# Kernel tuning notes

Hardware: AMD Instinct MI355X
Metric: run time of the kernel (lower is better)

Reference implementation:

```python
import math
import jax
import jax.numpy as jnp
from jax import lax

D_MODEL = 1024
BATCH = 4
SEQ = 4096
DEPTH = 2

GRID_W = 64
CTX_LEN = 256
EPS = 1e-6

MLA_HEADS = 8
Q_LORA = 384
KV_LORA = 256
QK_NOPE = 64
QK_ROPE = 32
V_HEAD = 64
ROPE_BASE = 10000.0
Q_BLOCK = 128
SM_SCALE = (QK_NOPE + QK_ROPE) ** -0.5

LRU_WIDTH = 512
LRU_BLOCKS = 8
LRU_BLOCK = LRU_WIDTH // LRU_BLOCKS
LRU_CONV = 4
LRU_C = 8.0

HY_WIDTH = 512
HY_ORDER = 2
HY_SHORT = 3
HY_EMB = 33
HY_HID = 64
HY_INNER = 2
HY_FAST_DECAY = 0.3
HY_SLOW_DECAY = 1.5
HY_DECAY_TARGET = 1e-2

FFN_HID = ((8 * D_MODEL + 3 * 256 - 1) // (3 * 256)) * 256

N_BRANCH = 3
MLA_IN = Q_LORA + KV_LORA + QK_ROPE
IN_SPLITS = (MLA_IN, MLA_IN + LRU_WIDTH, MLA_IN + 2 * LRU_WIDTH, MLA_IN + 2 * LRU_WIDTH + 3 * HY_WIDTH)
IN_WIDTH = IN_SPLITS[-1] + N_BRANCH * D_MODEL


F32 = jnp.float32


def rmsnorm(x, g):
    xf = x.astype(F32)
    y = xf * lax.rsqrt(jnp.mean(xf * xf, axis=-1, keepdims=True) + EPS)
    return (y * g.astype(F32)).astype(x.dtype)


def modulate(h, shift, scale):
    return h * (1 + scale) + shift


def ada_mods(cond, w, b):
    m = (jax.nn.silu(cond) @ w + b)[..., None, :]
    return jnp.split(m, 6, axis=-1)


def short_conv(u, w, b):
    k = w.shape[0]
    left = k // 2
    y = lax.conv_general_dilated(u, w[:, None, :].astype(u.dtype), window_strides=(1,),
                                 padding=[(left, k - 1 - left)],
                                 dimension_numbers=('NWC', 'WIO', 'NWC'),
                                 feature_group_count=u.shape[-1])
    return y + b


def axial_rope(x):
    n = x.shape[1]
    rows = n // GRID_W
    row = jnp.repeat(jnp.arange(rows, dtype=F32), GRID_W)
    col = jnp.tile(jnp.arange(GRID_W, dtype=F32), rows)
    seg = QK_ROPE // 2
    inv = 1.0 / (ROPE_BASE ** (jnp.arange(seg // 2, dtype=F32) * 2.0 / seg))

    def rot(xs, pos):
        ang = pos[:, None] * inv
        cos = jnp.cos(ang)[:, None, :]
        sin = jnp.sin(ang)[:, None, :]
        x1, x2 = jnp.split(xs, 2, axis=-1)
        return jnp.concatenate([x1 * cos - x2 * sin, x1 * sin + x2 * cos], axis=-1)

    out = jnp.concatenate([rot(x[..., :seg], row), rot(x[..., seg:], col)], axis=-1)
    return out.astype(x.dtype)


def mla_qkv(z, q_g, w_uq, kv_g, w_ukv, with_pos):
    b, n, _ = z.shape
    cq, ckv, kpe = jnp.split(z, [Q_LORA, Q_LORA + KV_LORA], axis=-1)
    q = (rmsnorm(cq, q_g) @ w_uq).reshape(b, n, MLA_HEADS, QK_NOPE + QK_ROPE)
    kv = (rmsnorm(ckv, kv_g) @ w_ukv).reshape(b, n, MLA_HEADS, QK_NOPE + V_HEAD)
    q_nope, q_pe = jnp.split(q, [QK_NOPE], axis=-1)
    k_nope, v = jnp.split(kv, [QK_NOPE], axis=-1)
    k_pe = kpe[:, :, None, :]
    if with_pos:
        q_pe = axial_rope(q_pe)
        k_pe = axial_rope(k_pe)
    k_pe = jnp.broadcast_to(k_pe, (b, n, MLA_HEADS, QK_ROPE))
    q = jnp.concatenate([q_nope, q_pe], axis=-1)
    k = jnp.concatenate([k_nope, k_pe], axis=-1)
    return q, k, v


def softmax_attend(q, k, v):
    s = jnp.einsum('bqhd,bkhd->bhqk', q, k).astype(F32) * SM_SCALE
    p = jax.nn.softmax(s, axis=-1).astype(v.dtype)
    return jnp.einsum('bhqk,bkhd->bqhd', p, v)


def blocked_attend(q, k, v):
    b, n, h, d = q.shape
    nb = n // Q_BLOCK
    qb = jnp.moveaxis(q.reshape(b, nb, Q_BLOCK, h, d), 1, 0)
    o = lax.map(lambda blk: softmax_attend(blk, k, v), qb)
    return jnp.moveaxis(o, 0, 1).reshape(b, n, h * v.shape[-1])


def block_diag_linear(u, w, bias):
    b, n, c = u.shape
    y = jnp.einsum('bngi,gij->bngj', u.reshape(b, n, LRU_BLOCKS, LRU_BLOCK), w)
    return y.reshape(b, n, c) + bias


def rglru_coeffs(u, w_a, b_a, w_x, b_x, lam):
    r = jax.nn.sigmoid(block_diag_linear(u, w_a, b_a).astype(F32))
    i = jax.nn.sigmoid(block_diag_linear(u, w_x, b_x).astype(F32))
    log_a = -LRU_C * r * jax.nn.softplus(-lam.astype(F32))
    a = jnp.exp(log_a)
    gain = jnp.sqrt(-jnp.expm1(2.0 * log_a))
    return a, gain * (i * u.astype(F32))


def _affine_combine(first, second):
    a1, b1 = first
    a2, b2 = second
    return a1 * a2, a2 * b1 + b2


def scan_forward(a, b, h0):
    b = b.at[:, 0].add(a[:, 0] * h0)
    return lax.associative_scan(_affine_combine, (a, b), axis=1)[1]


def scan_backward(a, b, h0):
    return jnp.flip(scan_forward(jnp.flip(a, 1), jnp.flip(b, 1), h0), 1)


def hyena_filters(n, w1, b1, w2, b2, freq, w_out):
    t = jnp.linspace(0.0, 1.0, n, dtype=F32)[:, None]
    bands = (HY_EMB - 1) // 2
    w = 2.0 * math.pi * jnp.arange(n, dtype=F32) / n
    f = jnp.linspace(1e-4, bands - 1, bands, dtype=F32)
    ang = w[:, None] * f[None, :]
    z = jnp.concatenate([t, jnp.cos(ang), -jnp.sin(ang)], axis=-1)
    fr = freq.astype(F32)
    h = jnp.sin(fr * (z @ w1.astype(F32) + b1.astype(F32)))
    for j in range(HY_INNER):
        h = jnp.sin(fr * (h @ w2[j].astype(F32) + b2[j].astype(F32)))
    h = (h @ w_out.astype(F32)).reshape(n, 2, HY_ORDER, HY_WIDTH)
    max_decay = math.log(HY_DECAY_TARGET) / HY_FAST_DECAY
    min_decay = math.log(HY_DECAY_TARGET) / HY_SLOW_DECAY
    deltas = jnp.abs(jnp.linspace(min_decay, max_decay, HY_WIDTH, dtype=F32))
    return h * jnp.exp(-t * deltas)[:, None, None, :]


def bidir_long_conv(u, h_fwd, h_bwd, skip):
    n = u.shape[1]
    k = jnp.concatenate([h_fwd[:1] + h_bwd[:1], h_fwd[1:], jnp.zeros_like(h_fwd[:1]), h_bwd[:0:-1]], axis=0)
    kf = jnp.fft.rfft(k, axis=0)
    uf = jnp.fft.rfft(u.astype(F32), n=2 * n, axis=1)
    y = jnp.fft.irfft(uf * kf[None], n=2 * n, axis=1)[:, :n]
    return y + u.astype(F32) * skip.astype(F32)


def hyena_mix(z, conv_w, conv_b, filt, skip):
    z = short_conv(z, conv_w, conv_b)
    v, x1, x2 = jnp.split(z, 3, axis=-1)
    y = x1.astype(F32) * bidir_long_conv(v, filt[:, 0, 0], filt[:, 1, 0], skip[0])
    y = x2.astype(F32) * bidir_long_conv(y, filt[:, 0, 1], filt[:, 1, 1], skip[1])
    return y.astype(z.dtype)


def merge_branches(gate_logits, ya, yb, yc, p):
    g = jax.nn.sigmoid(gate_logits.astype(F32)).astype(ya.dtype)
    ga, gb, gc = jnp.split(g, N_BRANCH, axis=-1)
    y = ga * (ya @ p['w_br_a']) + gb * (yb @ p['w_br_b']) + gc * (yc @ p['w_br_c'])
    return y @ p['w_out']


def swiglu(h, p):
    return (jax.nn.silu(h @ p['ffn_w_gate']) * (h @ p['ffn_w_up'])) @ p['ffn_w_down']


def trunk_layer(x, xc, c, c_ctx, p, ctx_out):
    sh1, sc1, g1, sh2, sc2, g2 = ada_mods(c, p['ada_w'], p['ada_b'])
    csh1, csc1, cg1, csh2, csc2, cg2 = ada_mods(c_ctx, p['ada_w'], p['ada_b'])
    z_lat = modulate(rmsnorm(x, p['norm1_g']), sh1, sc1) @ p['w_in']
    z_ctx = modulate(rmsnorm(xc, p['norm1_g']), csh1, csc1) @ p['w_in']
    mla_l, lx_l, lg_l, hy_l, gt_l = jnp.split(z_lat, IN_SPLITS, axis=-1)
    mla_c, lx_c, lg_c, hy_c, gt_c = jnp.split(z_ctx, IN_SPLITS, axis=-1)

    qc, kc, vc = mla_qkv(mla_c, p['q_norm_g'], p['w_uq'], p['kv_norm_g'], p['w_ukv'], False)
    ql, kl, vl = mla_qkv(mla_l, p['q_norm_g'], p['w_uq'], p['kv_norm_g'], p['w_ukv'], True)
    ya_l = blocked_attend(ql, jnp.concatenate([kc, kl], axis=1), jnp.concatenate([vc, vl], axis=1))

    uc = short_conv(lx_c, p['lru_conv_w'], p['lru_conv_b'])
    ul = short_conv(lx_l, p['lru_conv_w'], p['lru_conv_b'])
    fwd = (p['lru_wa'][0], p['lru_ba'][0], p['lru_wx'][0], p['lru_bx'][0], p['lru_lam'][0])
    bwd = (p['lru_wa'][1], p['lru_ba'][1], p['lru_wx'][1], p['lru_bx'][1], p['lru_lam'][1])
    h0 = jnp.zeros((xc.shape[0], LRU_WIDTH), F32)
    hcf = scan_forward(*rglru_coeffs(uc, *fwd), h0)
    hcb = scan_backward(*rglru_coeffs(uc, *bwd), h0)
    hlf = scan_forward(*rglru_coeffs(ul, *fwd), hcf[:, -1])
    hlb = scan_backward(*rglru_coeffs(ul, *bwd), hcb[:, 0])
    yb_l = (hlf + hlb).astype(lg_l.dtype) * jax.nn.gelu(lg_l)

    filt_args = (p['hy_w1'], p['hy_b1'], p['hy_w2'], p['hy_b2'], p['hy_freq'], p['hy_w_out'])
    yc_l = hyena_mix(hy_l, p['hy_conv_w'], p['hy_conv_b'], hyena_filters(x.shape[1], *filt_args), p['hy_skip'])

    x = x + g1 * merge_branches(gt_l, ya_l, yb_l, yc_l, p)
    x = x + g2 * swiglu(modulate(rmsnorm(x, p['norm2_g']), sh2, sc2), p)

    if ctx_out:
        ya_c = softmax_attend(qc, kc, vc).reshape(xc.shape[0], xc.shape[1], MLA_HEADS * V_HEAD)
        yb_c = (hcf + hcb).astype(lg_c.dtype) * jax.nn.gelu(lg_c)
        yc_c = hyena_mix(hy_c, p['hy_conv_w'], p['hy_conv_b'], hyena_filters(xc.shape[1], *filt_args), p['hy_skip'])
        xc = xc + cg1 * merge_branches(gt_c, ya_c, yb_c, yc_c, p)
        xc = xc + cg2 * swiglu(modulate(rmsnorm(xc, p['norm2_g']), csh2, csc2), p)
    return x, xc


def setup_inputs(seed: int = 0) -> dict:
    key = jax.random.key(seed)
    keys = iter(jax.random.split(key, 48))
    L, D = DEPTH, D_MODEL

    def nrm(shape, scale):
        return jax.random.normal(next(keys), shape, F32) * scale

    def gain(shape):
        return 1.0 + nrm(shape, 0.02)

    a_c = jax.random.uniform(next(keys), (L, 2, LRU_WIDTH), F32, 0.9, 0.999)
    a = a_c ** (1.0 / LRU_C)
    lam = jnp.log(a) - jnp.log1p(-a)
    return {
        'x': nrm((BATCH, SEQ, D), 1.0),
        'c': nrm((BATCH, D), 1.0),
        'ctx': nrm((BATCH, CTX_LEN, D), 1.0),
        'c_ctx': nrm((D,), 1.0),
        'ada_w': nrm((L, D, 6 * D), 0.5 * D ** -0.5),
        'ada_b': nrm((L, 6 * D), 0.02),
        'norm1_g': gain((L, D)),
        'norm2_g': gain((L, D)),
# ... rest of the reference not shown
```

## Files before the change

kernel.hip:

```cpp
#include <hip/hip_runtime.h>
#include <hip/hip_cooperative_groups.h>
#include <stdio.h>
namespace cg = cooperative_groups;

typedef unsigned short u16;
using bf16x8 = __attribute__((ext_vector_type(8))) short;
using f32x16 = __attribute__((ext_vector_type(16))) float;
using u32x4 = __attribute__((ext_vector_type(4))) unsigned;
using u32x2 = __attribute__((ext_vector_type(2))) unsigned;
using f32x2 = __attribute__((ext_vector_type(2))) float;
using f32x4 = __attribute__((ext_vector_type(4))) float;
static __device__ __forceinline__ u32x2 mk2(unsigned a, unsigned b) { u32x2 r; r.x = a; r.y = b; return r; }
static __device__ __forceinline__ f32x2 mkf2(float a, float b) { f32x2 r; r.x = a; r.y = b; return r; }
static __device__ __forceinline__ f32x4 mkf4(float a, float b, float c, float d) { f32x4 r; r.x = a; r.y = b; r.z = c; r.w = d; return r; }
#define DI __device__ __forceinline__
#define MFMA32(a, b, c) __builtin_amdgcn_mfma_f32_32x32x16_bf16((a), (b), (c), 0, 0, 0)

#define PANEL_W 4
#define REP_P0 1
#define REP_P1 1
#define REP_P2 1
#define REP_P3 1
#define REP_HY 1
#define REP_AT 1
// ... 34 lines not shown
constexpr size_t OFF_YCT = OFF_ZMLA;
constexpr size_t OFF_YC = OFF_ZHY;
constexpr size_t OFF_YM = OFF_K;
constexpr size_t W_INS = 0;
constexpr size_t W_ING = W_INS + 3328 * 1024;
constexpr size_t W_UQ = W_ING + 3072 * 1024;
constexpr size_t W_UKV = W_UQ + 768 * 384;
constexpr size_t W_BRA = W_UKV + 1024 * 256;
constexpr size_t W_BRB = W_BRA + 1024 * 512;
constexpr size_t W_BRC = W_BRB + 1024 * 512;
constexpr size_t W_OUT = W_BRC + 1024 * 512;
constexpr size_t W_LRU = W_OUT + 1024 * 1024;
constexpr size_t W_GU = 0;
constexpr size_t W_DN = W_GU + 5632 * 1024;

struct Params {
  const float *x, *c, *ctx, *c_ctx, *ada_w, *ada_b, *norm1_g, *norm2_g, *w_in, *q_norm_g, *w_uq, *kv_norm_g, *w_ukv,
      *lru_conv_w, *lru_conv_b, *lru_wa, *lru_ba, *lru_wx, *lru_bx, *lru_lam, *hy_conv_w, *hy_conv_b, *hy_w1, *hy_b1,
      *hy_w2, *hy_b2, *hy_freq, *hy_w_out, *hy_skip, *w_br_a, *w_br_b, *w_br_c, *w_out, *ffn_w_gate, *ffn_w_up,
      *ffn_w_down, *final_norm_g;
  float* out;
  char* ws;
};

typedef const Params __attribute__((address_space(4)))* KP;
static __device__ __forceinline__ KP lp(KP q) { asm volatile("" : "+s"(q)); return q; }
DI int tidx() { int t = __builtin_amdgcn_workitem_id_x(); asm volatile("" : "+v"(t)); return t; }
typedef __bf16 hwbf2 __attribute__((ext_vector_type(2)));
DI u16 f2bf(float x) { return __builtin_bit_cast(u16, (__bf16)x); }
DI float bf2f(u16 v) { return __uint_as_float(((unsigned)v) << 16); }
DI unsigned pack2(float lo, float hi) { f32x2 v; v.x = lo; v.y = hi; return __builtin_bit_cast(unsigned, __builtin_convertvector(v, hwbf2)); }
DI int crow(int r, int hh) { return (r & 3) + 8 * (r >> 2) + 4 * hh; }
DI float sigmoidf_(float x) { return __builtin_amdgcn_rcpf(1.f + __expf(-x)); }
DI float gelu_tanh(float x) {
  float u = 0.7978845608028654f * (x + 0.044715f * x * x * x);
  const float th = 1.f - 2.f * __builtin_amdgcn_rcpf(__expf(2.f * u) + 1.f);
  return 0.5f * x * (1.f + th);
}
DI float wave_sum(float v) {
#pragma unroll
  for (int o = 32; o > 0; o >>= 1) v += __shfl_xor(v, o);
  return v;
}
DI void zero_acc(f32x16& a) {
#pragma unroll
  for (int i = 0; i < 16; ++i) a[i] = 0.f;
}
DI void rowinfo(int row, int& b, int& t, int& isctx) {
  if (row < MLAT) { b = row >> 12; t = row & 4095; isctx = 0; }
  else { int rr = row - MLAT; b = rr >> 8; t = rr & 255; isctx = 1; }
}


#define XB_TMO      128
#define XB_XCNT(j)  (256  + 64 * (j))
#define XB_XSUB(j)  (1280 + 64 * (j))
#define XB_XGEN(j)  (2304 + 64 * (j))
#define XB_TOP      3328
#define XB_TOPGEN   3392
#define XCD_BAR_WORDS 3456
#define XB_SPIN_CAP (1u << 18)
#define LAS __attribute__((address_space(3)))
DI unsigned xb_ld(unsigned* p) { return __hip_atomic_load(p, __ATOMIC_RELAXED, __HIP_MEMORY_SCOPE_AGENT); }
DI unsigned xb_add(unsigned* p, unsigned v) { return __hip_atomic_fetch_add(p, v, __ATOMIC_RELAXED, __HIP_MEMORY_SCOPE_AGENT); }
DI unsigned xb_xcc_id() { return (unsigned)__builtin_amdgcn_s_getreg((3 << 11) | 20) & 0xFu; }
#define XB_SPIN(cond, bar) do { unsigned _sp = 0; while (cond) { __builtin_amdgcn_s_sleep(1); \
    if ((++_sp & 255u) == 0u) { if (xb_ld(&(bar)[XB_TMO])) break; if (_sp > XB_SPIN_CAP) { atomicAdd(&(bar)[XB_TMO], 1u); break; } } } } while (0)
struct XcdBarrier { unsigned* bar; unsigned x; volatile LAS unsigned* st; };
DI XcdBarrier xcd_barrier_post(unsigned* bar, volatile LAS unsigned* st) {
  XcdBarrier b; b.bar = bar; b.x = xb_xcc_id(); b.st = st;
  if (__builtin_amdgcn_workitem_id_x() == 0) (void)xb_add(&bar[XB_XCNT(b.x)], 1u);
  return b;
}
DI void xcd_barrier_complete(unsigned* bar, unsigned x, unsigned& nloc, unsigned& nx) {
  const unsigned G = gridDim.x * gridDim.y * gridDim.z;
  unsigned sum, cnt, mine, sp = 0u;
  for (;;) {
    sum = 0u; cnt = 0u; mine = 0u;
#pragma unroll
    for (unsigned j = 0; j < 16; ++j) { const unsigned c = xb_ld(&bar[XB_XCNT(j)]); sum += c; cnt += (c > 0u) ? 1u : 0u; mine = (j == x) ? c : mine; }
    if (sum == G) break;
    __builtin_amdgcn_s_sleep(1);
    if ((++sp & 255u) == 0u) { if (xb_ld(&bar[XB_TMO])) break; if (sp > XB_SPIN_CAP) { atomicAdd(&bar[XB_TMO], 1u); break; } }
  }
  nloc = mine > 0u ? mine : 1u; nx = cnt > 0u ? cnt : 1u;
}
DI void xcd_barrier(const XcdBarrier& b) {
  asm volatile("s_waitcnt vmcnt(0)" ::: "memory");
  __syncthreads();
  if (__builtin_amdgcn_workitem_id_x() == 0) {
    unsigned* bar = b.bar;
    __builtin_amdgcn_s_waitcnt(0);
    unsigned nloc = b.st[0], nx = b.st[1];
    if (nloc == 0u) { xcd_barrier_complete(bar, b.x, nloc, nx); b.st[0] = nloc; b.st[1] = nx; }
    const unsigned old = xb_add(&bar[XB_XSUB(b.x)], 1u);
    const unsigned gen = old / nloc;
    if (old + 1u == (gen + 1u) * nloc) {
      __builtin_amdgcn_fence(__ATOMIC_RELEASE, "agent");
      asm volatile("s_waitcnt vmcnt(0)" ::: "memory");
      const unsigned og = xb_add(&bar[XB_TOP], 1u);
      const unsigned tg = og / nx;
      if (og + 1u == (tg + 1u) * nx) xb_add(&bar[XB_TOPGEN], 1u);
      else XB_SPIN(xb_ld(&bar[XB_TOPGEN]) == tg, bar);
      __builtin_amdgcn_fence(__ATOMIC_ACQUIRE, "agent");
      xb_add(&bar[XB_XGEN(b.x)], 1u);
      asm volatile("s_waitcnt vmcnt(0)" ::: "memory");
// ... 359 lines not shown
  }
}

DI void norm_rows(KP p, int l, int which, int u, const float* xlat, const float* xctx) {
  const int lane = tidx() & 63, w = tidx() >> 6;
  const int row = u * 4 + w;
  int b, t, isctx;
  rowinfo(row, b, t, isctx);
  const float* xr = isctx ? (xctx + (size_t)(row - MLAT) * 1024) : (xlat + (size_t)row * 1024);
  const int ci = isctx ? 4 : b;
  const float* mods = (const float*)(p->ws + OFF_MODS) + (size_t)(l * 5 + ci) * 6144 + which * 3072;
  const float* g = (which ? p->norm2_g : p->norm1_g) + l * 1024;
  f32x4 v[4];
  float ss = 0;
#pragma unroll
  for (int j = 0; j < 4; ++j) {
    v[j] = *(const f32x4*)(xr + 4 * (lane + 64 * j));
    ss += v[j].x * v[j].x + v[j].y * v[j].y + v[j].z * v[j].z + v[j].w * v[j].w;
  }
  ss = wave_sum(ss);
  const float rstd = rsqrtf(ss * (1.f / 1024.f) + EPS);
  u16* H = (u16*)(p->ws + OFF_H) + (size_t)row * 1024;
#pragma unroll
  for (int j = 0; j < 4; ++j) {
    const int c0 = 4 * (lane + 64 * j);
    f32x4 gg = *(const f32x4*)(g + c0), sh = *(const f32x4*)(mods + c0), sc = *(const f32x4*)(mods + 1024 + c0);
    float o0 = v[j].x * rstd * gg.x * (1.f + sc.x) + sh.x;
    float o1 = v[j].y * rstd * gg.y * (1.f + sc.y) + sh.y;
    float o2 = v[j].z * rstd * gg.z * (1.f + sc.z) + sh.z;
    float o3 = v[j].w * rstd * gg.w * (1.f + sc.w) + sh.w;
    *(u32x2*)(H + c0) = mk2(pack2(o0, o1), pack2(o2, o3));
  }
}

DI void p2_inproj(KP p, int u, char* smem) {
  int mt, nt; tile_map(u, 136, 13, mt, nt, PANEL_W);
  const int lane = tidx() & 63, w = tidx() >> 6, wm = w >> 1, wn = w & 1, l31 = lane & 31, hh = lane >> 5;
  f32x16 acc[2][4];
#pragma unroll
  for (int i = 0; i < 2; ++i)
#pragma unroll
    for (int j = 0; j < 4; ++j) zero_acc(acc[i][j]);
  const u16* H = (const u16*)(p->ws + OFF_H);
  const u16* W = (const u16*)(p->ws + OFF_W) + W_INS;
  gemm_wide(acc, H + (size_t)mt * 128 * 1024, 1024, W + (size_t)nt * 256 * 1024, 1024, 1024, smem);
#pragma unroll
  for (int i = 0; i < 2; ++i)
#pragma unroll
    for (int j = 0; j < 4; ++j) {
      const int mrow0 = mt * 128 + wm * 64 + i * 32;
      const int n = nt * 256 + wn * 128 + j * 32 + l31;
      if (nt < 3) {
        if (n < 672) {
          u16* Z = (u16*)(p->ws + OFF_ZMLA);
#pragma unroll
          for (int r = 0; r < 16; ++r) Z[(size_t)(mrow0 + crow(r, hh)) * 672 + n] = f2bf(acc[i][j][r]);
        }
      } else if (nt < 7) {
        u16* Z = (u16*)(p->ws + (nt < 5 ? OFF_ZLX : OFF_ZLG));
        const int cc = n - (nt < 5 ? 768 : 1280);
#pragma unroll
        for (int r = 0; r < 16; ++r) Z[(size_t)(mrow0 + crow(r, hh)) * 512 + cc] = f2bf(acc[i][j][r]);
      } else {
        const int ch = n - 1792;
        u16* dst;
        if (mrow0 < MLAT) dst = (u16*)(p->ws + OFF_ZHY) + ((size_t)((mrow0 >> 12) * 1536 + ch)) * 4096 + (mrow0 & 4095);
        else { int rr = mrow0 - MLAT; dst = (u16*)(p->ws + OFF_ZHC) + ((size_t)((rr >> 8) * 1536 + ch)) * 256 + (rr & 255); }
#pragma unroll
        for (int q = 0; q < 4; ++q)
          *(u32x2*)(dst + 8 * q + 4 * hh) = mk2(pack2(acc[i][j][4 * q], acc[i][j][4 * q + 1]), pack2(acc[i][j][4 * q + 2], acc[i][j][4 * q + 3]));
      }
    }
}


DI void p2_inproj_half(KP p, int hu, char* smem) {
  int mt, ntw; tile_map(1536 + (hu >> 1), 136, 13, mt, ntw, PANEL_W);
  const int nt = ntw * 2 + (hu & 1);
  const int lane = tidx() & 63, w = tidx() >> 6, wm = w >> 1, wn = w & 1, l31 = lane & 31, hh = lane >> 5;
  f32x16 acc[2][2];
#pragma unroll
  for (int i = 0; i < 2; ++i)
#pragma unroll
    for (int j = 0; j < 2; ++j) zero_acc(acc[i][j]);
  const u16* H = (const u16*)(p->ws + OFF_H);
  const u16* W = (const u16*)(p->ws + OFF_W) + W_INS;
  gemm_main_np<2>(acc, H + (size_t)mt * 128 * 1024, 1024, 0, W + (size_t)nt * 128 * 1024, 1024, 1024, smem);
#pragma unroll
  for (int i = 0; i < 2; ++i)
#pragma unroll
    for (int j = 0; j < 2; ++j) {
      const int mrow0 = mt * 128 + wm * 64 + i * 32;
      const int n = nt * 128 + wn * 64 + j * 32 + l31;
      if (nt < 6) {
        if (n < 672) {
          u16* Z = (u16*)(p->ws + OFF_ZMLA);
#pragma unroll
          for (int r = 0; r < 16; ++r) Z[(size_t)(mrow0 + crow(r, hh)) * 672 + n] = f2bf(acc[i][j][r]);
        }
      } else if (nt < 14) {
        u16* Z = (u16*)(p->ws + (nt < 10 ? OFF_ZLX : OFF_ZLG));
        const int cc = n - (nt < 10 ? 768 : 1280);
#pragma unroll
        for (int r = 0; r < 16; ++r) Z[(size_t)(mrow0 + crow(r, hh)) * 512 + cc] = f2bf(acc[i][j][r]);
      } else {
        const int ch = n - 1792;
        u16* dst;
        if (mrow0 < MLAT) dst = (u16*)(p->ws + OFF_ZHY) + ((size_t)((mrow0 >> 12) * 1536 + ch)) * 4096 + (mrow0 & 4095);
        else { int rr = mrow0 - MLAT; dst = (u16*)(p->ws + OFF_ZHC) + ((size_t)((rr >> 8) * 1536 + ch)) * 256 + (rr & 255); }
#pragma unroll
        for (int q = 0; q < 4; ++q)
          *(u32x2*)(dst + 8 * q + 4 * hh) = mk2(pack2(acc[i][j][4 * q], acc[i][j][4 * q + 1]), pack2(acc[i][j][4 * q + 2], acc[i][j][4 * q + 3]));
      }
    }
}

DI void rope_consts(int e, int t, float& sn, float& cs) {
  const int i8 = e & 7;
  const float inv = __builtin_amdgcn_exp2f(-(float)i8 * 1.6609640474436813f);
  const float pos = (e < 16) ? (float)(t >> 6) : (float)(t & 63);
  const float rev = pos * inv * 0.15915494309189535f;
  sn = __builtin_amdgcn_sinf(rev);
  cs = __builtin_amdgcn_cosf(rev);
}
DI void row_rstd(const u16* Z, int row0, int col0, int ncol, float* rs) {
  const int tid = tidx(), rl = tid >> 1, half = tid & 1, per = ncol >> 1;
  const u16* src = Z + (size_t)(row0 + rl) * 672 + col0 + half * per;
  float s = 0;
  for (int i = 0; i < per; i += 8) {
    u32x4 v = *(const u32x4*)(src + i);
    unsigned vv[4] = {v.x, v.y, v.z, v.w};
#pragma unroll
    for (int q = 0; q < 4; ++q) {
      float a = __uint_as_float(vv[q] << 16), b = __uint_as_float(vv[q] & 0xffff0000u);
      s += a * a + b * b;
    }
  }
  s += __shfl_xor(s, 1);
  if (half == 0) rs[rl] = rsqrtf(s / (float)ncol + EPS);
}
DI void p3_qproj(KP p, int u, char* smem) {
  int mt, nt; tile_map(u, 136, 6, mt, nt);
  const int lane = tidx() & 63, w = tidx() >> 6, wm = w >> 1, wn = w & 1, l31 = lane & 31, hh = lane >> 5;
  float* rs = (float*)(smem + 73728);
  const u16* Z = (const u16*)(p->ws + OFF_ZMLA);
  __syncthreads();
  row_rstd(Z, mt * 128, 0, 384, rs);
  f32x16 acc[2][2];
#pragma unroll
  for (int i = 0; i < 2; ++i)
#pragma unroll
    for (int j = 0; j < 2; ++j) zero_acc(acc[i][j]);
  const u16* W = (const u16*)(p->ws + OFF_W) + W_UQ;
  gemm_main<2>(acc, Z + (size_t)mt * 128 * 672, 672, 0, W + (size_t)nt * 128 * 384, 384, 384, smem);
  u16* Q = (u16*)(p->ws + OFF_Q);
  const bool lat = (mt * 128) < MLAT;
#pragma unroll
// ... 189 lines not shown
        const int t = th * 32 + crow(r, hh);
        float hv = sb[cl * 65 + t];
        hsum[r] = dir ? (hsum[r] + hv) : hv;
      }
    }
    __syncthreads();
  }
  if (pass == 3) {
    u16* Zlg = (u16*)(p->ws + OFF_ZLG);
#pragma unroll
    for (int r = 0; r < 16; ++r) {
      const int t = th * 32 + crow(r, hh);
      const size_t idx = (size_t)(base + t) * 512 + cg;
      const u16 ov = f2bf(hsum[r] * gelu_tanh(bf2f(Zlg[idx])));
      if (dummy) ((u16*)(p->ws + OFF_END))[(size_t)((base + t) & 2047) * 512 + cg] = ov; else Zlg[idx] = ov;
    }
  }
}

DI void attn_unit(KP p, int u, char* smem, int dummy = 0) {
  int b, hd, qrow0, nkt;
  if (u < 512) { b = u >> 7; hd = (u >> 4) & 7; qrow0 = b * 4096 + (u & 15) * 256; nkt = 68; }
  else { int uu = u - 512; b = uu >> 3; hd = uu & 7; qrow0 = MLAT + b * 256; nkt = 4; }
  const int tid = tidx(), lane = tid & 63, w = tid >> 6, l31 = lane & 31, hh = lane >> 5;
  u16* Ks = (u16*)smem;
  u16* Vs = Ks + 64 * 104;
  u16* Q = (u16*)(p->ws + OFF_Q);
  const u16* Kg = (const u16*)(p->ws + OFF_K) + (size_t)(b * 8 + hd) * NKEY * 96;
  const u16* Vg = (const u16*)(p->ws + OFF_VT) + (size_t)(b * 8 + hd) * 64 * NKEY;
  const int qrow = qrow0 + w * 64 + l31;
  bf16x8 qf[2][6];
#pragma unroll
  for (int g = 0; g < 2; ++g)
#pragma unroll
    for (int s = 0; s < 6; ++s) qf[g][s] = *(const bf16x8*)(Q + (size_t)(qrow + 32 * g) * 768 + hd * 96 + s * 16 + hh * 8);
  f32x16 O[2][2];
#pragma unroll
  for (int g = 0; g < 2; ++g) { zero_acc(O[g][0]); zero_acc(O[g][1]); }
  float mrun[2] = {-1e30f, -1e30f}, lsum[2] = {0.f, 0.f};
  const float scl = 0.10206207261596577f * 1.4426950408889634f;
  u32x4 rk[3], rv[2];
  auto loadt = [&](int kt) {
#pragma unroll
    for (int i = 0; i < 3; ++i) {
      int c = tid + 256 * i, key = c / 12, part = c % 12;
      rk[i] = *(const u32x4*)(Kg + (size_t)(kt * 64 + key) * 96 + part * 8);
    }
#pragma unroll
    for (int i = 0; i < 2; ++i) {
      int c = tid + 256 * i, dv = c >> 3, part = c & 7;
      rv[i] = *(const u32x4*)(Vg + (size_t)dv * NKEY + kt * 64 + part * 8);
    }
  };
  auto storet = [&](int buf) {
    u16* Kb = Ks + buf * 11008;
    u16* Vb = Kb + 64 * 104;
#pragma unroll
    for (int i = 0; i < 3; ++i) {
      int c = tid + 256 * i, key = c / 12, part = c % 12;
      *(u32x4*)(Kb + key * 104 + part * 8) = rk[i];
    }
#pragma unroll
    for (int i = 0; i < 2; ++i) {
      int c = tid + 256 * i, dv = c >> 3, part = c & 7;
      *(u32x2*)(Vb + dv * 68 + part * 8) = mk2(rv[i].x, rv[i].y);
      *(u32x2*)(Vb + dv * 68 + part * 8 + 4) = mk2(rv[i].z, rv[i].w);
    }
  };
  loadt(0);
  __syncthreads();
  storet(0);
  if (nkt > 1) loadt(1);
  __syncthreads();
  for (int kt = 0; kt < nkt; ++kt) {
    const int cur = kt & 1;
    if (kt + 1 < nkt) { storet(cur ^ 1); if (kt + 2 < nkt) loadt(kt + 2); }
    const u16* Kc = Ks + cur * 11008;
    const u16* Vc = Kc + 64 * 104;
    f32x16 S[2][2];
#pragma unroll
    for (int g = 0; g < 2; ++g) { zero_acc(S[g][0]); zero_acc(S[g][1]); }
#pragma unroll
    for (int mt = 0; mt < 2; ++mt)
#pragma unroll
      for (int s = 0; s < 6; ++s) {
        const bf16x8 a = *(const bf16x8*)(Kc + (mt * 32 + l31) * 104 + s * 16 + hh * 8);
        S[0][mt] = MFMA32(a, qf[0][s], S[0][mt]);
        S[1][mt] = MFMA32(a, qf[1][s], S[1][mt]);
      }
    asm volatile("s_nop 15\n\ts_nop 15" ::: "memory");
#pragma unroll
    for (int g = 0; g < 2; ++g) {
      float mx = -1e30f;
#pragma unroll
      for (int mt = 0; mt < 2; ++mt)
#pragma unroll
        for (int r = 0; r < 16; ++r) mx = fmaxf(mx, S[g][mt][r]);
      mx = fmaxf(mx, __shfl_xor(mx, 32)) * scl;
      const float mnew = fmaxf(mrun[g], mx);
      const float alpha = __builtin_amdgcn_exp2f(mrun[g] - mnew);
      mrun[g] = mnew;
      float ps = 0.f;
#pragma unroll
      for (int mt = 0; mt < 2; ++mt)
#pragma unroll
        for (int r = 0; r < 16; ++r) { float e = __builtin_amdgcn_exp2f(fmaf(S[g][mt][r], scl, -mnew)); S[g][mt][r] = e; ps += e; }
      lsum[g] = lsum[g] * alpha + ps;
      if (__builtin_amdgcn_ballot_w64(alpha != 1.f) != 0ull) {
#pragma unroll
        for (int d = 0; d < 2; ++d)
#pragma unroll
          for (int r = 0; r < 16; ++r) O[g][d][r] *= alpha;
      }
    }
#pragma unroll
    for (int mt = 0; mt < 2; ++mt)
#pragma unroll
      for (int s2 = 0; s2 < 2; ++s2) {
        bf16x8 pf[2];
#pragma unroll
        for (int g = 0; g < 2; ++g) {
          unsigned pk[4];
#pragma unroll
          for (int q = 0; q < 4; ++q) pk[q] = pack2(S[g][mt][8 * s2 + 2 * q], S[g][mt][8 * s2 + 2 * q + 1]);
          pf[g] = __builtin_bit_cast(bf16x8, (u32x4{pk[0], pk[1], pk[2], pk[3]}));
        }
#pragma unroll
        for (int d = 0; d < 2; ++d) {
          const u16* vp = Vc + (d * 32 + l31) * 68 + mt * 32 + s2 * 16 + 4 * hh;
          u32x2 lo = *(const u32x2*)vp, hi = *(const u32x2*)(vp + 8);
          const bf16x8 va = __builtin_bit_cast(bf16x8, (u32x4{lo.x, lo.y, hi.x, hi.y}));
          O[0][d] = MFMA32(va, pf[0], O[0][d]);
          O[1][d] = MFMA32(va, pf[1], O[1][d]);
        }
      }
    asm volatile("s_nop 15\n\ts_nop 15" ::: "memory");
    __syncthreads();
  }
#pragma unroll
  for (int g = 0; g < 2; ++g) {
    const float lt = lsum[g] + __shfl_xor(lsum[g], 32);
    const float inv = 1.f / lt;
    u16* dst = Q + (size_t)(qrow + 32 * g) * 768 + hd * 96;
    if (dummy) dst = (u16*)(p->ws + OFF_END) + (size_t)((qrow + 32 * g) & 1023) * 768 + hd * 96;
#pragma unroll
    for (int d = 0; d < 2; ++d)
#pragma unroll
      for (int q = 0; q < 4; ++q)
        *(u32x2*)(dst + d * 32 + 8 * q + 4 * hh) =
            mk2(pack2(O[g][d][4 * q] * inv, O[g][d][4 * q + 1] * inv), pack2(O[g][d][4 * q + 2] * inv, O[g][d][4 * q + 3] * inv));
  }
}

DI f32x2 cmul(f32x2 a, f32x2 b) { return mkf2(a.x * b.x - a.y * b.y, a.x * b.y + a.y * b.x); }
#define SW(x) ((x) ^ ((((x) >> 5) & 1) * 5) ^ ((((x) >> 6) & 1) * 26))
DI void fft8192(f32x2* buf, const f32x2* __restrict__ tw) {
  const int tid = tidx();
#pragma unroll 1
  for (int ls = 0; ls < 12; ls += 2) {
    const int s = 1 << ls;
    f32x2 a[8], b[8], c[8], d[8];
    __syncthreads();
#pragma unroll
    for (int e = 0; e < 8; ++e) {
      const int i = tid + 256 * e;
      const int pi = SW(i);
      a[e] = buf[pi]; b[e] = buf[pi + 2048]; c[e] = buf[pi + 4096]; d[e] = buf[pi + 6144];
    }
    __syncthreads();
#pragma unroll
    for (int e = 0; e < 8; ++e) {
      const int i = tid + 256 * e;
      const int q = i & (s - 1);
      const int ps = i - q;
      const float rev = (float)ps * (1.f / 8192.f);
      const f32x2 w1 = mkf2(__builtin_amdgcn_cosf(rev), -__builtin_amdgcn_sinf(rev));
      const f32x2 w2 = cmul(w1, w1), w3 = cmul(w1, w2);
      const f32x2 apc = mkf2(a[e].x + c[e].x, a[e].y + c[e].y), amc = mkf2(a[e].x - c[e].x, a[e].y - c[e].y);
      const f32x2 bpd = mkf2(b[e].x + d[e].x, b[e].y + d[e].y), bmd = mkf2(b[e].x - d[e].x, b[e].y - d[e].y);
      const int o = 4 * i - 3 * q;
      buf[SW(o)] = mkf2(apc.x + bpd.x, apc.y + bpd.y);
      buf[SW(o + s)] = cmul(w1, mkf2(amc.x + bmd.y, amc.y - bmd.x));
      buf[SW(o + 2 * s)] = cmul(w2, mkf2(apc.x - bpd.x, apc.y - bpd.y));
      buf[SW(o + 3 * s)] = cmul(w3, mkf2(amc.x - bmd.y, amc.y + bmd.x));
    }
  }
  {
    f32x2 a[16], b[16];
    __syncthreads();
#pragma unroll
// ... 170 lines not shown
    *(u32x4*)(d + 8) = u32x4{o[4], o[5], o[6], o[7]};
  }
}

DI void p5_merge(KP p, int u, int mtiles, char* smem) {
  int mt, nt; tile_map(u, mtiles, 8, mt, nt);
  const int lane = tidx() & 63, w = tidx() >> 6, wm = w >> 1, wn = w & 1, l31 = lane & 31, hh = lane >> 5;
  const u16* W = (const u16*)(p->ws + OFF_W);
  const u16* H = (const u16*)(p->ws + OFF_H) + (size_t)mt * 128 * 1024;
  f32x16 out[2][2];
#pragma unroll
  for (int i = 0; i < 2; ++i)
#pragma unroll
    for (int j = 0; j < 2; ++j) zero_acc(out[i][j]);
#pragma unroll 1
  for (int br = 0; br < 3; ++br) {
    f32x16 acc[2][2];
#pragma unroll
    for (int i = 0; i < 2; ++i)
#pragma unroll
      for (int j = 0; j < 2; ++j) zero_acc(acc[i][j]);
    gemm_main_np<2>(acc, H, 1024, 0, W + W_ING + (size_t)(br * 1024 + nt * 128) * 1024, 1024, 1024, smem);
    unsigned gp[2][2][8];
#pragma unroll
    for (int i = 0; i < 2; ++i)
#pragma unroll
      for (int j = 0; j < 2; ++j)
#pragma unroll
        for (int q = 0; q < 8; ++q) {
          gp[i][j][q] = pack2(sigmoidf_(acc[i][j][2 * q]), sigmoidf_(acc[i][j][2 * q + 1]));
          acc[i][j][2 * q] = 0.f; acc[i][j][2 * q + 1] = 0.f;
        }
    const u16* A;
    int lda, amode = 0;
    if (br == 0) { A = (const u16*)(p->ws + OFF_Q) + (size_t)mt * 128 * 768; lda = 768; amode = 1; }
    else if (br == 1) { A = (const u16*)(p->ws + OFF_ZLG) + (size_t)mt * 128 * 512; lda = 512; }
    else { A = (const u16*)(p->ws + OFF_YC) + (size_t)mt * 128 * 512; lda = 512; }
    gemm_main_np<2>(acc, A, lda, amode, W + W_BRA + (size_t)br * 1024 * 512 + (size_t)nt * 128 * 512, 512, 512, smem);
#pragma unroll
    for (int i = 0; i < 2; ++i)
#pragma unroll
      for (int j = 0; j < 2; ++j)
#pragma unroll
        for (int q = 0; q < 8; ++q) {
          out[i][j][2 * q] += __uint_as_float(gp[i][j][q] << 16) * acc[i][j][2 * q];
          out[i][j][2 * q + 1] += __uint_as_float(gp[i][j][q] & 0xffff0000u) * acc[i][j][2 * q + 1];
        }
  }
  u16* YM = (u16*)(p->ws + OFF_YM);
#pragma unroll
  for (int i = 0; i < 2; ++i)
#pragma unroll
    for (int j = 0; j < 2; ++j) {
      const int mrow0 = mt * 128 + wm * 64 + i * 32, n = nt * 128 + wn * 64 + j * 32 + l31;
#pragma unroll
      for (int r = 0; r < 16; ++r) YM[(size_t)(mrow0 + crow(r, hh)) * 1024 + n] = f2bf(out[i][j][r]);
    }
}


DI void p5_merge_half(KP p, int u, int mt_off, char* smem) {
  const int mt = mt_off + (u >> 4), nt = u & 15;
  const int lane = tidx() & 63, w = tidx() >> 6, wm = w >> 1, wn = w & 1, l31 = lane & 31, hh = lane >> 5;
  const u16* W = (const u16*)(p->ws + OFF_W);
  const u16* H = (const u16*)(p->ws + OFF_H) + (size_t)mt * 128 * 1024;
  f32x16 out[2][1];
  zero_acc(out[0][0]); zero_acc(out[1][0]);
#pragma unroll 1
  for (int br = 0; br < 3; ++br) {
    f32x16 ag[2][1], ay[2][1];
    zero_acc(ag[0][0]); zero_acc(ag[1][0]); zero_acc(ay[0][0]); zero_acc(ay[1][0]);
    gemm_main_np<1>(ag, H, 1024, 0, W + W_ING + (size_t)(br * 1024 + nt * 64) * 1024, 1024, 1024, smem);
    const u16* A;
    int lda, amode = 0;
    if (br == 0) { A = (const u16*)(p->ws + OFF_Q) + (size_t)mt * 128 * 768; lda = 768; amode = 1; }
    else if (br == 1) { A = (const u16*)(p->ws + OFF_ZLG) + (size_t)mt * 128 * 512; lda = 512; }
    else { A = (const u16*)(p->ws + OFF_YC) + (size_t)mt * 128 * 512; lda = 512; }
    gemm_main_np<1>(ay, A, lda, amode, W + W_BRA + (size_t)br * 1024 * 512 + (size_t)nt * 64 * 512, 512, 512, smem);
#pragma unroll
    for (int i = 0; i < 2; ++i)
#pragma unroll
      for (int r = 0; r < 16; ++r) out[i][0][r] += sigmoidf_(ag[i][0][r]) * ay[i][0][r];
  }
  u16* YM = (u16*)(p->ws + OFF_YM);
#pragma unroll
  for (int i = 0; i < 2; ++i) {
    const int mrow0 = mt * 128 + wm * 64 + i * 32, n = nt * 64 + wn * 32 + l31;
#pragma unroll
    for (int r = 0; r < 16; ++r) YM[(size_t)(mrow0 + crow(r, hh)) * 1024 + n] = f2bf(out[i][0][r]);
  }
}

DI void resid_gemm(KP p, int l, int u, int mtiles, int which, const u16* A, int K, const u16* Wt, const float* xlat_in,
                   const float* xctx_in, float* xlat_out, float* xctx_out, char* smem, int dummy = 0, int mt_off = 0) {
  int mt, nt; tile_map(u, mtiles, 8, mt, nt); mt += mt_off;
  const int lane = tidx() & 63, w = tidx() >> 6, wm = w >> 1, wn = w & 1, l31 = lane & 31, hh = lane >> 5;
  f32x16 acc[2][2];
#pragma unroll
  for (int i = 0; i < 2; ++i)
#pragma unroll
    for (int j = 0; j < 2; ++j) zero_acc(acc[i][j]);
  gemm_main<2>(acc, A + (size_t)mt * 128 * K, K, 0, Wt + (size_t)nt * 128 * K, K, K, smem);
  int b, t0, isctx;
  rowinfo(mt * 128, b, t0, isctx);
  const float* gate = (const float*)(p->ws + OFF_MODS) + (size_t)(l * 5 + (isctx ? 4 : b)) * 6144 + which * 3072 + 2048;
#pragma unroll
  for (int i = 0; i < 2; ++i)
#pragma unroll
    for (int j = 0; j < 2; ++j) {
      const int mrow0 = mt * 128 + wm * 64 + i * 32, n = nt * 128 + wn * 64 + j * 32 + l31;
      const float gv = gate[n];
#pragma unroll
      for (int r = 0; r < 16; ++r) {
        const int row = mrow0 + crow(r, hh);
        if (dummy) ((float*)(p->ws + OFF_H))[(size_t)(row & 8191) * 1024 + n] = xlat_in[(size_t)(row & 8191) * 1024 + n] + gv * acc[i][j][r];
        else if (!isctx) xlat_out[(size_t)row * 1024 + n] = xlat_in[(size_t)row * 1024 + n] + gv * acc[i][j][r];
        else { size_t o = (size_t)(row - MLAT) * 1024 + n; xctx_out[o] = xctx_in[o] + gv * acc[i][j][r]; }
      }
    }
}


DI void resid_wide(KP p, int l, int u, int which, const u16* A, int K, const u16* Wt, const float* xin, float* xout, char* smem) {
  int mt, nt; tile_map(u, 128, 4, mt, nt);
  const int lane = tidx() & 63, w = tidx() >> 6, wm = w >> 1, wn = w & 1, l31 = lane & 31, hh = lane >> 5;
  f32x16 acc[2][4];
#pragma unroll
  for (int i = 0; i < 2; ++i)
#pragma unroll
    for (int j = 0; j < 4; ++j) zero_acc(acc[i][j]);
  gemm_wide(acc, A + (size_t)mt * 128 * K, K, Wt + (size_t)nt * 256 * K, K, K, smem);
  const int b = (mt * 128) >> 12;
  const float* gate = (const float*)(p->ws + OFF_MODS) + (size_t)(l * 5 + b) * 6144 + which * 3072 + 2048;
#pragma unroll
  for (int i = 0; i < 2; ++i)
#pragma unroll
    for (int j = 0; j < 4; ++j) {
      const int mrow0 = mt * 128 + wm * 64 + i * 32, n = nt * 256 + wn * 128 + j * 32 + l31;
      const float gv = gate[n];
#pragma unroll
      for (int r = 0; r < 16; ++r) {
        const size_t o = (size_t)(mrow0 + crow(r, hh)) * 1024 + n;
        xout[o] = xin[o] + gv * acc[i][j][r];
      }
    }
}


DI void resid_ctx_half(KP p, int l, int u, int which, const u16* A, int K, const u16* Wt, const float* xin, float* xout, char* smem) {
  const int mt = 128 + (u >> 4), nt = u & 15;
  const int lane = tidx() & 63, w = tidx() >> 6, wm = w >> 1, wn = w & 1, l31 = lane & 31, hh = lane >> 5;
  f32x16 acc[2][1];
  zero_acc(acc[0][0]); zero_acc(acc[1][0]);
  gemm_main_np<1>(acc, A + (size_t)mt * 128 * K, K, 0, Wt + (size_t)nt * 64 * K, K, K, smem);
  const float* gate = (const float*)(p->ws + OFF_MODS) + (size_t)(l * 5 + 4) * 6144 + which * 3072 + 2048;
#pragma unroll
  for (int i = 0; i < 2; ++i) {
    const int mrow0 = (mt - 128) * 128 + wm * 64 + i * 32, n = nt * 64 + wn * 32 + l31;
    const float gv = gate[n];
#pragma unroll
    for (int r = 0; r < 16; ++r) {
      const size_t o = (size_t)(mrow0 + crow(r, hh)) * 1024 + n;
      xout[o] = xin[o] + gv * acc[i][0][r];
    }
  }
}

DI void p8_ffn_gu(KP p, int u, int mtiles, char* smem) {
  int mt, nt; tile_map(u, mtiles, 22, mt, nt, PANEL_W);
  const int lane = tidx() & 63, w = tidx() >> 6, wm = w >> 1, wn = w & 1, l31 = lane & 31, hh = lane >> 5;
  f32x16 acc[2][4];
#pragma unroll
  for (int i = 0; i < 2; ++i)
#pragma unroll
    for (int j = 0; j < 4; ++j) zero_acc(acc[i][j]);
  const u16* H = (const u16*)(p->ws + OFF_H);
  const u16* W = (const u16*)(p->ws + OFF_W) + W_GU;
  gemm_wide(acc, H + (size_t)mt * 128 * 1024, 1024, W + (size_t)nt * 256 * 1024, 1024, 1024, smem);
  u16* act = (u16*)(p->ws + OFF_ACT);
#pragma unroll
  for (int i = 0; i < 2; ++i)
#pragma unroll
    for (int jp = 0; jp < 2; ++jp) {
      const int mrow0 = mt * 128 + wm * 64 + i * 32, uu = (nt * 2 + wn) * 64 + jp * 32 + l31;
#pragma unroll
      for (int r = 0; r < 16; ++r) {
        const float gt = acc[i][2 * jp][r], up = acc[i][2 * jp + 1][r];
        act[(size_t)(mrow0 + crow(r, hh)) * FFN + uu] = f2bf(gt * __builtin_amdgcn_rcpf(1.f + __expf(-gt)) * up);
      }
    }
}


DI void p8_ffn_gu_half(KP p, int hu, char* smem) {
  int mt, ntw; tile_map(2560 + (hu >> 1), 128, 22, mt, ntw, PANEL_W);
  const int nt = ntw * 2 + (hu & 1);
  const int lane = tidx() & 63, w = tidx() >> 6, wm = w >> 1, wn = w & 1, l31 = lane & 31, hh = lane >> 5;
  f32x16 acc[2][2];
#pragma unroll
  for (int i = 0; i < 2; ++i)
#pragma unroll
    for (int j = 0; j < 2; ++j) zero_acc(acc[i][j]);
  const u16* H = (const u16*)(p->ws + OFF_H);
  const u16* W = (const u16*)(p->ws + OFF_W) + W_GU;
  gemm_main_np<2>(acc, H + (size_t)mt * 128 * 1024, 1024, 0, W + (size_t)nt * 128 * 1024, 1024, 1024, smem);
  u16* act = (u16*)(p->ws + OFF_ACT);
#pragma unroll
  for (int i = 0; i < 2; ++i) {
    const int mrow0 = mt * 128 + wm * 64 + i * 32, uu = nt * 64 + wn * 32 + l31;
#pragma unroll
    for (int r = 0; r < 16; ++r) {
      const float gt = acc[i][0][r], up = acc[i][1][r];
      act[(size_t)(mrow0 + crow(r, hh)) * FFN + uu] = f2bf(gt * __builtin_amdgcn_rcpf(1.f + __expf(-gt)) * up);
    }
  }
}

DI void final_norm(KP p, int u) {
  const int lane = tidx() & 63, w = tidx() >> 6;
  const int row = u * 4 + w;
  float* xr = p->out + (size_t)row * 1024;
  f32x4 v[4];
  float ss = 0;
#pragma unroll
  for (int j = 0; j < 4; ++j) {
    v[j] = *(const f32x4*)(xr + 4 * (lane + 64 * j));
    ss += v[j].x * v[j].x + v[j].y * v[j].y + v[j].z * v[j].z + v[j].w * v[j].w;
  }
  ss = wave_sum(ss);
  const float rstd = rsqrtf(ss * (1.f / 1024.f) + EPS);
#pragma unroll
  for (int j = 0; j < 4; ++j) {
    const int c0 = 4 * (lane + 64 * j);
    f32x4 gg = *(const f32x4*)(p->final_norm_g + c0);
    *(f32x4*)(xr + c0) = mkf4(v[j].x * rstd * gg.x, v[j].y * rstd * gg.y, v[j].z * rstd * gg.z, v[j].w * rstd * gg.w);
  }
}

__global__ void __launch_bounds__(256, 2) trunk_megakernel(Params pk) {
#define XC ((float*)(lp(p)->ws + OFF_XC))
#define xlat_in (l ? (const float*)lp(p)->out : lp(p)->x)
#define xctx_in (l ? (const float*)XC : lp(p)->ctx)
#define mtiles (l ? 128 : 136)
#define mrows (mtiles * 128)
  const KP p = (KP)__builtin_amdgcn_kernarg_segment_ptr();
  __shared__ __attribute__((aligned(16))) char smem[74240];
  __shared__ u32x4 xb_words;
  if (tidx() == 0) xb_words = u32x4{0u, 0u, 0u, 0u};
  __syncthreads();
  (void)xcd_barrier_post((unsigned*)(p->ws + OFF_BAR), (volatile LAS unsigned*)&xb_words);
#define GBAR() { XcdBarrier xb_; xb_.bar = (unsigned*)(lp(p)->ws + OFF_BAR); xb_.x = xb_xcc_id(); xb_.st = (volatile LAS unsigned*)&xb_words; xcd_barrier(xb_); }
  const int G = gridDim.x, B = blockIdx.x;

  for (int rep = 0; rep < REP_P0; ++rep)
  for (int u = B; u < 384 + 2112; u += G) {
    if (u < 384) p0_mods(lp(p), u, smem);
    else p0_hid(lp(p), u - 384, smem);
  }
  GBAR();

#pragma unroll 1
  for (int l = 0; l < 2; ++l) {

    for (int rep = 0; rep < REP_P1; ++rep)
    for (int u = B; u < MALL / 4 + CV1_UNITS + 1024; u += G) {
      if (u < MALL / 4) norm_rows(lp(p), l, 0, u, xlat_in, xctx_in);
      else if (u < MALL / 4 + CV1_UNITS) conv_stage1(lp(p), l, u - MALL / 4, smem);
      else filt_unit(lp(p), l, u - MALL / 4 - CV1_UNITS);
    }
    GBAR();
    for (int rep = 0; rep < REP_P2; ++rep)
    for (int u = B; u < 1536 + 464; u += G) {
      if (u < 1536) p2_inproj(lp(p), u, smem);
      else p2_inproj_half(lp(p), u - 1536, smem);
    }
    GBAR();
    for (int rep = 0; rep < REP_P3; ++rep)
    for (int u = B; u < 816 + 1088 + 2176 + 2176; u += G) {
      if (u < 816) p3_qproj(lp(p), u, smem);
      else if (u < 1904) p3_kvproj(lp(p), u - 816, smem);
      else if (u < 4080) p3_kpe(lp(p), u - 1904);
      else lru_unit(lp(p), l, u - 4080, 1, smem);
    }
    GBAR();
    {
      const int nattn = l ? 512 : 544;
      for (int rep = 1; rep < REP_HY; ++rep)
        for (int u = B; u < 512; u += G) hyena_unit(lp(p), l, u, smem);
      for (int rep = 1; rep < REP_AT; ++rep)
        for (int u = B; u < nattn; u += G) attn_unit(lp(p), u, smem, 1);
      for (int u = B; u < 512; u += G) hyena_unit(lp(p), l, u, smem);
      for (int u = B; u < nattn; u += G) attn_unit(lp(p), u, smem);
    }
    GBAR();
    for (int rep = 0; rep < REP_L3; ++rep)
      for (int u = B; u < 2176 + (l ? 2048 : 2176); u += G) {
        if (u < 2176) { if (l == 0 || ((u % 544) >> 3) >= 4) lru_unit(lp(p), l, u, 3, smem, rep + 1 < REP_L3); }
        else yc_transpose_unit(lp(p), u - 2176, smem);
      }
    for (int rep = 1; rep < REP_SY; ++rep) GBAR();
    GBAR();
    for (int u = B; u < 1024 + (l ? 0 : 128); u += G) {
      if (u < 1024) p5_merge(lp(p), u, 128, smem);
      else p5_merge_half(lp(p), u - 1024, 128, smem);
    }
    GBAR();
    for (int u = B; u < 512 + (l ? 0 : 128); u += G) {
      if (u < 512) resid_wide(lp(p), l, u, 0, (const u16*)(p->ws + OFF_YM), 1024, (const u16*)(p->ws + OFF_W) + W_OUT, xlat_in, p->out, smem);
      else resid_ctx_half(lp(p), l, u - 512, 0, (const u16*)(p->ws + OFF_YM), 1024, (const u16*)(p->ws + OFF_W) + W_OUT, xctx_in, XC, smem);
    }
    GBAR();
    for (int rep = 0; rep < REP_P7; ++rep)
    for (int u = B; u < mrows / 4 + CV2_UNITS; u += G) {
      if (u < mrows / 4) norm_rows(lp(p), l, 1, u, p->out, XC);
      else conv_stage2(lp(p), l, u - mrows / 4, smem);
    }
    GBAR();
    if (l == 0) { for (int u = B; u < 136 * 22; u += G) p8_ffn_gu(lp(p), u, 136, smem); }
    else {
      for (int u = B; u < 2560 + 512; u += G) {
        if (u < 2560) p8_ffn_gu(lp(p), u, 128, smem);
        else p8_ffn_gu_half(lp(p), u - 2560, smem);
      }
    }
    GBAR();
    for (int u = B; u < 512 + (l ? 0 : 128); u += G) {
      if (u < 512) resid_wide(lp(p), l, u, 1, (const u16*)(p->ws + OFF_ACT), FFN, (const u16*)(p->ws + OFF_W) + W_DN, p->out, p->out, smem);
      else resid_ctx_half(lp(p), l, u - 512, 1, (const u16*)(p->ws + OFF_ACT), FFN, (const u16*)(p->ws + OFF_W) + W_DN, XC, XC, smem);
    }
    GBAR();
  }
  for (int u = B; u < MLAT / 4; u += G) final_norm(lp(p), u);
}
#undef XC
#undef xlat_in
#undef xctx_in
#undef mtiles
#undef mrows

extern "C" void kernel_launch(void* const* d_in, const int* in_sizes, int n_in, void* d_out, int out_size, void* d_ws,
                              size_t ws_size, hipStream_t stream) {
  static int grid_blocks = 0;
  if (!grid_blocks) {
    int dev = 0, cus = 0, per_cu = 0;
    hipGetDevice(&dev);
    hipDeviceGetAttribute(&cus, hipDeviceAttributeMultiprocessorCount, dev);
    hipOccupancyMaxActiveBlocksPerMultiprocessor(&per_cu, trunk_megakernel, 256, 0);
    if (per_cu > 2) per_cu = 2;
    if (per_cu < 1) per_cu = 1;
    grid_blocks = cus * per_cu;
// ... 13 lines not shown
```

Before: 4.023 ms.

## Pack bf16 epilogue stores via DPP lane swap, single-buffer attention KV tiles

Adds a store helper that swaps values between adjacent lanes with DPP so each lane writes a packed pair of bf16 values (32-bit) instead of scattered 16-bit stores. The helper is used in the input-projection, merge and FFN gate/up epilogues. The attention loop drops double-buffered K/V shared memory for a single buffer with register prefetch and an extra barrier per tile, which lowers LDS use but loses some overlap. It also removes the layer-1 skip condition in the LRU stage so every LRU unit runs in both layers, which adds work.

```diff
diff --git a/kernel.hip b/kernel.hip
--- a/kernel.hip
+++ b/kernel.hip
@@ -110,6 +110,21 @@
 }
 
 
+DI void store_tile_bf16(u16* base, size_t ld, const f32x16& v, int l31, int hh) {
+  const int o = l31 & 1;
+  const unsigned m = 0u - (unsigned)o;
+  u16* ptr = base + (size_t)(4 * hh + o) * ld + (l31 & ~1);
+#pragma unroll
+  for (int k = 0; k < 8; ++k) {
+    const unsigned a = __float_as_uint(v[2 * k]), bq = __float_as_uint(v[2 * k + 1]);
+    const unsigned keep = (a & ~m) | (bq & m);
+    const unsigned send = (bq & ~m) | (a & m);
+    const unsigned recv = (unsigned)__builtin_amdgcn_mov_dpp((int)send, 0xB1, 0xF, 0xF, true);
+    const unsigned lo = (keep & ~m) | (recv & m), hi = (recv & ~m) | (keep & m);
+    *(unsigned*)(ptr + (size_t)((2 * k & 3) + 8 * (2 * k >> 2)) * ld) = pack2(__uint_as_float(lo), __uint_as_float(hi));
+  }
+}
+
 #define XB_TMO      128
 #define XB_XCNT(j)  (256  + 64 * (j))
 #define XB_XSUB(j)  (1280 + 64 * (j))
@@ -575,15 +590,12 @@
       const int n = nt * 256 + wn * 128 + j * 32 + l31;
       if (nt < 3) {
         if (n < 672) {
-          u16* Z = (u16*)(p->ws + OFF_ZMLA);
-#pragma unroll
-          for (int r = 0; r < 16; ++r) Z[(size_t)(mrow0 + crow(r, hh)) * 672 + n] = f2bf(acc[i][j][r]);
+          store_tile_bf16((u16*)(p->ws + OFF_ZMLA) + (size_t)mrow0 * 672 + (n - l31), 672, acc[i][j], l31, hh);
         }
       } else if (nt < 7) {
         u16* Z = (u16*)(p->ws + (nt < 5 ? OFF_ZLX : OFF_ZLG));
         const int cc = n - (nt < 5 ? 768 : 1280);
-#pragma unroll
-        for (int r = 0; r < 16; ++r) Z[(size_t)(mrow0 + crow(r, hh)) * 512 + cc] = f2bf(acc[i][j][r]);
+        store_tile_bf16(Z + (size_t)mrow0 * 512 + (cc - l31), 512, acc[i][j], l31, hh);
       } else {
         const int ch = n - 1792;
         u16* dst;
@@ -617,15 +629,12 @@
       const int n = nt * 128 + wn * 64 + j * 32 + l31;
       if (nt < 6) {
         if (n < 672) {
-          u16* Z = (u16*)(p->ws + OFF_ZMLA);
-#pragma unroll
-          for (int r = 0; r < 16; ++r) Z[(size_t)(mrow0 + crow(r, hh)) * 672 + n] = f2bf(acc[i][j][r]);
+          store_tile_bf16((u16*)(p->ws + OFF_ZMLA) + (size_t)mrow0 * 672 + (n - l31), 672, acc[i][j], l31, hh);
         }
       } else if (nt < 14) {
         u16* Z = (u16*)(p->ws + (nt < 10 ? OFF_ZLX : OFF_ZLG));
         const int cc = n - (nt < 10 ? 768 : 1280);
-#pragma unroll
-        for (int r = 0; r < 16; ++r) Z[(size_t)(mrow0 + crow(r, hh)) * 512 + cc] = f2bf(acc[i][j][r]);
+        store_tile_bf16(Z + (size_t)mrow0 * 512 + (cc - l31), 512, acc[i][j], l31, hh);
       } else {
         const int ch = n - 1792;
         u16* dst;
@@ -921,31 +930,22 @@
       rv[i] = *(const u32x4*)(Vg + (size_t)dv * NKEY + kt * 64 + part * 8);
     }
   };
-  auto storet = [&](int buf) {
-    u16* Kb = Ks + buf * 11008;
-    u16* Vb = Kb + 64 * 104;
+  loadt(0);
+  for (int kt = 0; kt < nkt; ++kt) {
+    __syncthreads();
 #pragma unroll
     for (int i = 0; i < 3; ++i) {
       int c = tid + 256 * i, key = c / 12, part = c % 12;
-      *(u32x4*)(Kb + key * 104 + part * 8) = rk[i];
+      *(u32x4*)(Ks + key * 104 + part * 8) = rk[i];
     }
 #pragma unroll
     for (int i = 0; i < 2; ++i) {
       int c = tid + 256 * i, dv = c >> 3, part = c & 7;
-      *(u32x2*)(Vb + dv * 68 + part * 8) = mk2(rv[i].x, rv[i].y);
-      *(u32x2*)(Vb + dv * 68 + part * 8 + 4) = mk2(rv[i].z, rv[i].w);
-    }
-  };
-  loadt(0);
-  __syncthreads();
-  storet(0);
-  if (nkt > 1) loadt(1);
-  __syncthreads();
-  for (int kt = 0; kt < nkt; ++kt) {
-    const int cur = kt & 1;
-    if (kt + 1 < nkt) { storet(cur ^ 1); if (kt + 2 < nkt) loadt(kt + 2); }
-    const u16* Kc = Ks + cur * 11008;
-    const u16* Vc = Kc + 64 * 104;
+      *(u32x2*)(Vs + dv * 68 + part * 8) = mk2(rv[i].x, rv[i].y);
+      *(u32x2*)(Vs + dv * 68 + part * 8 + 4) = mk2(rv[i].z, rv[i].w);
+    }
+    __syncthreads();
+    if (kt + 1 < nkt) loadt(kt + 1);
     f32x16 S[2][2];
 #pragma unroll
     for (int g = 0; g < 2; ++g) { zero_acc(S[g][0]); zero_acc(S[g][1]); }
@@ -953,7 +953,7 @@
     for (int mt = 0; mt < 2; ++mt)
 #pragma unroll
       for (int s = 0; s < 6; ++s) {
-        const bf16x8 a = *(const bf16x8*)(Kc + (mt * 32 + l31) * 104 + s * 16 + hh * 8);
+        const bf16x8 a = *(const bf16x8*)(Ks + (mt * 32 + l31) * 104 + s * 16 + hh * 8);
         S[0][mt] = MFMA32(a, qf[0][s], S[0][mt]);
         S[1][mt] = MFMA32(a, qf[1][s], S[1][mt]);
       }
@@ -996,7 +996,7 @@
         }
 #pragma unroll
         for (int d = 0; d < 2; ++d) {
-          const u16* vp = Vc + (d * 32 + l31) * 68 + mt * 32 + s2 * 16 + 4 * hh;
+          const u16* vp = Vs + (d * 32 + l31) * 68 + mt * 32 + s2 * 16 + 4 * hh;
           u32x2 lo = *(const u32x2*)vp, hi = *(const u32x2*)(vp + 8);
           const bf16x8 va = __builtin_bit_cast(bf16x8, (u32x4{lo.x, lo.y, hi.x, hi.y}));
           O[0][d] = MFMA32(va, pf[0], O[0][d]);
@@ -1004,7 +1004,6 @@
         }
       }
     asm volatile("s_nop 15\n\ts_nop 15" ::: "memory");
-    __syncthreads();
   }
 #pragma unroll
   for (int g = 0; g < 2; ++g) {
@@ -1281,9 +1280,8 @@
   for (int i = 0; i < 2; ++i)
 #pragma unroll
     for (int j = 0; j < 2; ++j) {
-      const int mrow0 = mt * 128 + wm * 64 + i * 32, n = nt * 128 + wn * 64 + j * 32 + l31;
-#pragma unroll
-      for (int r = 0; r < 16; ++r) YM[(size_t)(mrow0 + crow(r, hh)) * 1024 + n] = f2bf(out[i][j][r]);
+      const int mrow0 = mt * 128 + wm * 64 + i * 32, n0 = nt * 128 + wn * 64 + j * 32;
+      store_tile_bf16(YM + (size_t)mrow0 * 1024 + n0, 1024, out[i][j], l31, hh);
     }
 }
 
@@ -1314,9 +1312,8 @@
   u16* YM = (u16*)(p->ws + OFF_YM);
 #pragma unroll
   for (int i = 0; i < 2; ++i) {
-    const int mrow0 = mt * 128 + wm * 64 + i * 32, n = nt * 64 + wn * 32 + l31;
-#pragma unroll
-    for (int r = 0; r < 16; ++r) YM[(size_t)(mrow0 + crow(r, hh)) * 1024 + n] = f2bf(out[i][0][r]);
+    const int mrow0 = mt * 128 + wm * 64 + i * 32, n0 = nt * 64 + wn * 32;
+    store_tile_bf16(YM + (size_t)mrow0 * 1024 + n0, 1024, out[i][0], l31, hh);
   }
 }
 
@@ -1411,12 +1408,14 @@
   for (int i = 0; i < 2; ++i)
 #pragma unroll
     for (int jp = 0; jp < 2; ++jp) {
-      const int mrow0 = mt * 128 + wm * 64 + i * 32, uu = (nt * 2 + wn) * 64 + jp * 32 + l31;
+      const int mrow0 = mt * 128 + wm * 64 + i * 32, uu0 = (nt * 2 + wn) * 64 + jp * 32;
+      f32x16 tv;
 #pragma unroll
       for (int r = 0; r < 16; ++r) {
         const float gt = acc[i][2 * jp][r], up = acc[i][2 * jp + 1][r];
-        act[(size_t)(mrow0 + crow(r, hh)) * FFN + uu] = f2bf(gt * __builtin_amdgcn_rcpf(1.f + __expf(-gt)) * up);
-      }
+        tv[r] = gt * __builtin_amdgcn_rcpf(1.f + __expf(-gt)) * up;
+      }
+      store_tile_bf16(act + (size_t)mrow0 * FFN + uu0, FFN, tv, l31, hh);
     }
 }
 
@@ -1436,12 +1435,14 @@
   u16* act = (u16*)(p->ws + OFF_ACT);
 #pragma unroll
   for (int i = 0; i < 2; ++i) {
-    const int mrow0 = mt * 128 + wm * 64 + i * 32, uu = nt * 64 + wn * 32 + l31;
+    const int mrow0 = mt * 128 + wm * 64 + i * 32, uu0 = nt * 64 + wn * 32;
+    f32x16 tv;
 #pragma unroll
     for (int r = 0; r < 16; ++r) {
       const float gt = acc[i][0][r], up = acc[i][1][r];
-      act[(size_t)(mrow0 + crow(r, hh)) * FFN + uu] = f2bf(gt * __builtin_amdgcn_rcpf(1.f + __expf(-gt)) * up);
-    }
+      tv[r] = gt * __builtin_amdgcn_rcpf(1.f + __expf(-gt)) * up;
+    }
+    store_tile_bf16(act + (size_t)mrow0 * FFN + uu0, FFN, tv, l31, hh);
   }
 }
 
@@ -1524,7 +1525,7 @@
     GBAR();
     for (int rep = 0; rep < REP_L3; ++rep)
       for (int u = B; u < 2176 + (l ? 2048 : 2176); u += G) {
-        if (u < 2176) { if (l == 0 || ((u % 544) >> 3) >= 4) lru_unit(lp(p), l, u, 3, smem, rep + 1 < REP_L3); }
+        if (u < 2176) lru_unit(lp(p), l, u, 3, smem, rep + 1 < REP_L3);
         else yc_transpose_unit(lp(p), u - 2176, smem);
       }
     for (int rep = 1; rep < REP_SY; ++rep) GBAR();
```

Result: no change. 3.964 ms (-1.5%).
